# Kernel tuning notes

Hardware: AMD Instinct MI355X
Metric: run time of the kernel (lower is better)

The kernel has to match this reference:

```python
"""Hybrid chunk-causal streaming-encoder trunk (YOCO-style dual path).

Layers 0..N_A_LAYERS-1: pre-RMSNorm S5 diagonal state-space mixer (64 groups of 16
channels, each driving a 64-dim complex-diagonal MIMO state, ZOH discretised,
associative scan over positions, Re(C s) + D u, GELU, GLU), then a SwiGLU FFN.
After the last S5 layer (including its FFN) one shared K/V is computed: RMSNorm,
then a single projection to [K1 | K2 | V] with partial rotary on K1/K2.
Layers N_A_LAYERS..DEPTH-1: pre-RMSNorm differential attention (own queries Q1/Q2,
learned lambda, per-head RMSNorm, (1 - lambda_init) scale, output projection)
reading the shared K/V under the block-causal chunk mask, then a SwiGLU FFN.
Final RMSNorm.

Input  x: (BATCH, SEQ, D_MODEL) float32.  Output: (BATCH, SEQ, D_MODEL).
"""
import math
import jax, jax.numpy as jnp
from jax import lax

D_MODEL = 1024
BATCH = 1
SEQ = 16384
DEPTH = 2

CHUNK = 64
N_A_LAYERS = DEPTH // 2
N_B_LAYERS = DEPTH - N_A_LAYERS
SSM_GROUP = 16
N_GROUPS = D_MODEL // SSM_GROUP
SSM_STATE = 64
DT_MIN = 1e-3
DT_MAX = 1e-1
N_HEADS = 8
HEAD_DIM = 64
V_DIM = 2 * HEAD_DIM
ROT_DIM = HEAD_DIM // 4
ROPE_THETA = 500000.0
Q_BLOCK = 128
LAMBDA_INIT_STD = 0.1
FFN_HIDDEN = ((8 * D_MODEL + 3 * 256 - 1) // (3 * 256)) * 256
EPS = 1e-6


def rmsnorm(x, g):
    xf = x.astype(jnp.float32)
    xf = xf * lax.rsqrt(jnp.mean(xf * xf, axis=-1, keepdims=True) + EPS)
    return (xf * g.astype(jnp.float32)).astype(x.dtype)


def apply_partial_rope(x, pos):
    half = ROT_DIM // 2
    inv_freq = ROPE_THETA ** (-jnp.arange(half, dtype=jnp.float32) * 2.0 / ROT_DIM)
    ang = pos.astype(jnp.float32)[:, None] * inv_freq[None, :]
    cos = jnp.cos(ang)[None, :, None, :]
    sin = jnp.sin(ang)[None, :, None, :]
    xf = x.astype(jnp.float32)
    x1 = xf[..., :half]
    x2 = xf[..., half:ROT_DIM]
    rest = xf[..., ROT_DIM:]
    return jnp.concatenate([x1 * cos - x2 * sin, x2 * cos + x1 * sin, rest], axis=-1)


def swiglu(hn, w1, w3, w2):
    return (jax.nn.silu(hn @ w1) * (hn @ w3)) @ w2


def _cdiag_combine(e1, e2):
    a1r, a1i, b1r, b1i = e1
    a2r, a2i, b2r, b2i = e2
    return (a2r * a1r - a2i * a1i,
            a2r * a1i + a2i * a1r,
            a2r * b1r - a2i * b1i + b2r,
            a2r * b1i + a2i * b1r + b2i)


def s5_mixer(u, lam_re, lam_im, log_dt, b_re, b_im, c_re, c_im, d_skip, w_glu):
    f32 = jnp.float32
    bsz, L, _ = u.shape
    uf = u.astype(f32)
    lr, li = lam_re.astype(f32), lam_im.astype(f32)
    dt = jnp.exp(log_dt.astype(f32))[:, None]
    mag = jnp.exp(lr * dt)
    abar_re, abar_im = mag * jnp.cos(li * dt), mag * jnp.sin(li * dt)
    nr, ni = abar_re - 1.0, abar_im
    den = lr * lr + li * li
    fr = (nr * lr + ni * li) / den
    fi = (ni * lr - nr * li) / den
    br, bi = b_re.astype(f32), b_im.astype(f32)
    bb_re = fr[..., None] * br - fi[..., None] * bi
    bb_im = fr[..., None] * bi + fi[..., None] * br
    ug = uf.reshape(bsz, L, N_GROUPS, SSM_GROUP)
    bu_re = jnp.einsum('blgc,gpc->blgp', ug, bb_re)
    bu_im = jnp.einsum('blgc,gpc->blgp', ug, bb_im)
    a_re = jnp.broadcast_to(abar_re, bu_re.shape)
    a_im = jnp.broadcast_to(abar_im, bu_im.shape)
    _, _, s_re, s_im = lax.associative_scan(_cdiag_combine, (a_re, a_im, bu_re, bu_im), axis=1)
    y = (jnp.einsum('blgp,gcp->blgc', s_re, c_re.astype(f32))
         - jnp.einsum('blgp,gcp->blgc', s_im, c_im.astype(f32)))
    y = y.reshape(bsz, L, D_MODEL) + d_skip.astype(f32) * uf
    z = jax.nn.gelu(y)
    za, zb = jnp.split(z @ w_glu.astype(f32), 2, axis=-1)
    return (za * jax.nn.sigmoid(zb)).astype(u.dtype)


def shared_kv(h, kv_norm_g, w_kv, pos):
    bsz, L, _ = h.shape
    kv = rmsnorm(h, kv_norm_g) @ w_kv
    hk = N_HEADS * HEAD_DIM
    k1 = kv[..., :hk].reshape(bsz, L, N_HEADS, HEAD_DIM)
    k2 = kv[..., hk:2 * hk].reshape(bsz, L, N_HEADS, HEAD_DIM)
    v = kv[..., 2 * hk:].reshape(bsz, L, N_HEADS, V_DIM).astype(jnp.float32)
    return apply_partial_rope(k1, pos), apply_partial_rope(k2, pos), v


def diff_attention(hn, k1, k2, v, w_q, lq1, lk1, lq2, lk2, subln_g, w_o, lam_init, pos):
    f32 = jnp.float32
    bsz, L, _ = hn.shape
    hq = N_HEADS * HEAD_DIM
    q = hn @ w_q
    q1 = apply_partial_rope(q[..., :hq].reshape(bsz, L, N_HEADS, HEAD_DIM), pos)
    q2 = apply_partial_rope(q[..., hq:].reshape(bsz, L, N_HEADS, HEAD_DIM), pos)
    lam = (jnp.exp(jnp.sum(lq1.astype(f32) * lk1.astype(f32)))
           - jnp.exp(jnp.sum(lq2.astype(f32) * lk2.astype(f32))) + lam_init)
    nblk = L // Q_BLOCK
    q1b = q1.reshape(bsz, nblk, Q_BLOCK, N_HEADS, HEAD_DIM).transpose(1, 0, 2, 3, 4)
    q2b = q2.reshape(bsz, nblk, Q_BLOCK, N_HEADS, HEAD_DIM).transpose(1, 0, 2, 3, 4)
    qpos = pos.reshape(nblk, Q_BLOCK)
    k_chunk = pos // CHUNK
    scale = HEAD_DIM ** -0.5

    def block(args):
        q1c, q2c, qp = args
        mask = (k_chunk[None, :] <= (qp // CHUNK)[:, None])[None, None]
        s1 = jnp.einsum('bqhd,bkhd->bhqk', q1c, k1) * scale
        s2 = jnp.einsum('bqhd,bkhd->bhqk', q2c, k2) * scale
        p1 = jax.nn.softmax(jnp.where(mask, s1, -jnp.inf), axis=-1)
        p2 = jax.nn.softmax(jnp.where(mask, s2, -jnp.inf), axis=-1)
        return jnp.einsum('bhqk,bkhe->bqhe', p1 - lam * p2, v)

    o = lax.map(block, (q1b, q2b, qpos))
    o = o.transpose(1, 0, 2, 3, 4).reshape(bsz, L, N_HEADS, V_DIM)
    o = rmsnorm(o, subln_g) * (1.0 - lam_init)
    return o.reshape(bsz, L, N_HEADS * V_DIM).astype(hn.dtype) @ w_o


def setup_inputs(seed: int = 0) -> dict:
    key = jax.random.key(seed)
    ks = jax.random.split(key, 32)
    f32 = jnp.float32
    D, F, G, P, C = D_MODEL, FFN_HIDDEN, N_GROUPS, SSM_STATE, SSM_GROUP
    nrm = lambda k, shape, s: jax.random.normal(k, shape, f32) * s
    x = jax.random.normal(ks[0], (BATCH, SEQ, D), f32)
    norm_mix_g = 1.0 + nrm(ks[1], (DEPTH, D), 0.02)
    norm_ffn_g = 1.0 + nrm(ks[2], (DEPTH, D), 0.02)
    ffn_w1 = nrm(ks[3], (DEPTH, D, F), D ** -0.5)
    ffn_w3 = nrm(ks[4], (DEPTH, D, F), D ** -0.5)
    ffn_w2 = nrm(ks[5], (DEPTH, F, D), F ** -0.5)
    ssm_lam_re = -0.5 + nrm(ks[6], (N_A_LAYERS, G, P), 0.01)
    ssm_lam_im = math.pi * jnp.arange(P, dtype=f32)[None, None, :] + nrm(ks[7], (N_A_LAYERS, G, P), 0.01)
    ssm_log_dt = jax.random.uniform(ks[8], (N_A_LAYERS, G), f32, math.log(DT_MIN), math.log(DT_MAX))
    ssm_b_re = nrm(ks[9], (N_A_LAYERS, G, P, C), (0.5 / C) ** 0.5)
    ssm_b_im = nrm(ks[10], (N_A_LAYERS, G, P, C), (0.5 / C) ** 0.5)
    ssm_c_re = nrm(ks[11], (N_A_LAYERS, G, C, P), (0.5 / P) ** 0.5)
    ssm_c_im = nrm(ks[12], (N_A_LAYERS, G, C, P), (0.5 / P) ** 0.5)
    ssm_d = nrm(ks[13], (N_A_LAYERS, D), 1.0)
    ssm_w_glu = nrm(ks[14], (N_A_LAYERS, D, 2 * D), D ** -0.5)
    kv_norm_g = 1.0 + nrm(ks[15], (D,), 0.02)
    w_kv = nrm(ks[16], (D, 2 * N_HEADS * HEAD_DIM + N_HEADS * V_DIM), D ** -0.5)
    attn_w_q = nrm(ks[17], (N_B_LAYERS, D, 2 * N_HEADS * HEAD_DIM), D ** -0.5)
    attn_lq1 = nrm(ks[18], (N_B_LAYERS, HEAD_DIM), LAMBDA_INIT_STD)
    attn_lk1 = nrm(ks[19], (N_B_LAYERS, HEAD_DIM), LAMBDA_INIT_STD)
    attn_lq2 = nrm(ks[20], (N_B_LAYERS, HEAD_DIM), LAMBDA_INIT_STD)
    attn_lk2 = nrm(ks[21], (N_B_LAYERS, HEAD_DIM), LAMBDA_INIT_STD)
    attn_subln_g = 1.0 + nrm(ks[22], (N_B_LAYERS, V_DIM), 0.02)
    attn_w_o = nrm(ks[23], (N_B_LAYERS, N_HEADS * V_DIM, D), (N_HEADS * V_DIM) ** -0.5)
    final_norm_g = 1.0 + nrm(ks[24], (D,), 0.02)
    return {"x": x, "norm_mix_g": norm_mix_g, "norm_ffn_g": norm_ffn_g,
            "ffn_w1": ffn_w1, "ffn_w3": ffn_w3, "ffn_w2": ffn_w2,
            "ssm_lam_re": ssm_lam_re, "ssm_lam_im": ssm_lam_im, "ssm_log_dt": ssm_log_dt,
            "ssm_b_re": ssm_b_re, "ssm_b_im": ssm_b_im, "ssm_c_re": ssm_c_re, "ssm_c_im": ssm_c_im,
            "ssm_d": ssm_d, "ssm_w_glu": ssm_w_glu, "kv_norm_g": kv_norm_g, "w_kv": w_kv,
            "attn_w_q": attn_w_q, "attn_lq1": attn_lq1, "attn_lk1": attn_lk1,
            "attn_lq2": attn_lq2, "attn_lk2": attn_lk2, "attn_subln_g": attn_subln_g,
            "attn_w_o": attn_w_o, "final_norm_g": final_norm_g}


def reference(x, norm_mix_g, norm_ffn_g, ffn_w1, ffn_w3, ffn_w2,
              ssm_lam_re, ssm_lam_im, ssm_log_dt, ssm_b_re, ssm_b_im, ssm_c_re, ssm_c_im,
              ssm_d, ssm_w_glu, kv_norm_g, w_kv,
              attn_w_q, attn_lq1, attn_lk1, attn_lq2, attn_lk2, attn_subln_g, attn_w_o,
              final_norm_g):
    L = x.shape[1]
    pos = jnp.arange(L, dtype=jnp.int32)
    h = x
    k1 = k2 = v = None
    for l in range(DEPTH):
        hn = rmsnorm(h, norm_mix_g[l])
        if l < N_A_LAYERS:
            h = h + s5_mixer(hn, ssm_lam_re[l], ssm_lam_im[l], ssm_log_dt[l],
                             ssm_b_re[l], ssm_b_im[l], ssm_c_re[l], ssm_c_im[l],
                             ssm_d[l], ssm_w_glu[l])
        else:
            if l == N_A_LAYERS:
                k1, k2, v = shared_kv(h, kv_norm_g, w_kv, pos)
            j = l - N_A_LAYERS
            lam_init = 0.8 - 0.6 * math.exp(-0.3 * l)
            h = h + diff_attention(hn, k1, k2, v, attn_w_q[j], attn_lq1[j], attn_lk1[j],
                                   attn_lq2[j], attn_lk2[j], attn_subln_g[j], attn_w_o[j],
                                   lam_init, pos)
        h = h + swiglu(rmsnorm(h, norm_ffn_g[l]), ffn_w1[l], ffn_w3[l], ffn_w2[l])
    return rmsnorm(h, final_norm_g)
```

## Files before the change

kernel.hip:

```cpp
#include <hip/hip_runtime.h>
#include <hip/hip_cooperative_groups.h>
#include <stdint.h>
#include <string.h>
#include <stdio.h>
namespace cg = cooperative_groups;

typedef unsigned short bf16_t;
typedef short bf16x8 __attribute__((ext_vector_type(8)));
typedef float f32x16 __attribute__((ext_vector_type(16)));
typedef float f32x4 __attribute__((ext_vector_type(4)));
typedef float f32x2 __attribute__((ext_vector_type(2)));
typedef unsigned u32x4 __attribute__((ext_vector_type(4)));
typedef unsigned u32x2 __attribute__((ext_vector_type(2)));

#define L_SEQ 16384
#define DM 1024
#define FFN 2816
#define NTHREADS 512
#ifndef REP_ATTN
#define REP_ATTN 1
#endif
#ifndef REP_UP
#define REP_UP 1
#endif
#define REP_GLU 1
#define REP_KVQ 1
#define REP_S5 1
#define REP_SLOC 1
#define REP_PREP 1
#define LDS_BYTES 139280
#define EPSV 1e-6f
#define LAM_INIT 0.35550906759096927f
#define QSCALE 0.18033688011112042f

static constexpr size_t MiB = 1024ull * 1024ull;
static constexpr size_t OFF_WGLU = 0;
static constexpr size_t OFF_WUP0 = 4 * MiB;
static constexpr size_t OFF_WDN0 = 15 * MiB;
static constexpr size_t OFF_WKVQ = 20 * MiB + MiB / 2;
static constexpr size_t OFF_WO = 26 * MiB + MiB / 2;
static constexpr size_t OFF_WUP1 = 28 * MiB + MiB / 2;
static constexpr size_t OFF_WDN1 = 39 * MiB + MiB / 2;
static constexpr size_t OFF_SSQ = 45 * MiB;
static constexpr size_t OFF_A64 = 49 * MiB;
static constexpr size_t OFF_BAR = 49 * MiB + MiB / 2;
static constexpr size_t OFF_A = 50 * MiB;
static constexpr size_t OFF_HN0 = OFF_A;
static constexpr size_t OFF_Z = OFF_A + 32 * MiB;
static constexpr size_t OFF_ACT = OFF_A;
static constexpr size_t OFF_K1 = OFF_A;
static constexpr size_t OFF_K2 = OFF_A + 16 * MiB;
static constexpr size_t OFF_VT = OFF_A + 32 * MiB;
static constexpr size_t OFF_Q1 = OFF_A + 64 * MiB;
static constexpr size_t OFF_Q2 = OFF_A + 80 * MiB;
static constexpr size_t OFF_B = 146 * MiB;
static constexpr size_t OFF_KT = OFF_B;
static constexpr size_t OFF_W1 = OFF_B + 4 * MiB;
static constexpr size_t OFF_W3 = OFF_B + 20 * MiB;
static constexpr size_t OFF_SLOC = OFF_B + 36 * MiB;
static constexpr size_t OFF_SPREV = OFF_B + 44 * MiB;
static constexpr size_t OFF_HB = OFF_B;
static constexpr size_t OFF_ON = OFF_B + 32 * MiB;

struct WJob { const float* src; bf16_t* dst; const float* gain; int K; int N; int ldsrc; int col0; int mode; int rowoff; float scale; int tile0; int ntn; int pad; };

struct Params {
    const float *x, *norm_mix_g, *norm_ffn_g, *ffn_w1, *ffn_w3, *ffn_w2;
    const float *lam_re, *lam_im, *log_dt, *b_re, *b_im, *c_re, *c_im, *ssm_d, *w_glu;
    const float *kv_norm_g, *w_kv, *w_q, *lq1, *lk1, *lq2, *lk2, *subln_g, *w_o, *final_g;
    float* out;
    char* ws;
    WJob jobs[12];
    int njobs; int ntiles_w;
};

__device__ __forceinline__ int get_tid(int wave_s) { int t = wave_s * 64 + (int)__builtin_amdgcn_mbcnt_hi(~0u, __builtin_amdgcn_mbcnt_lo(~0u, 0u)); asm volatile("" : "+v"(t)); return t; }
__device__ __forceinline__ unsigned pk_bf16(float lo, float hi) { unsigned r; asm("v_cvt_pk_bf16_f32 %0, %1, %2" : "=v"(r) : "v"(lo), "v"(hi)); return r; }
__device__ __forceinline__ float bf_lo(unsigned u) { return __uint_as_float(u << 16); }
__device__ __forceinline__ float bf_hi(unsigned u) { return __uint_as_float(u & 0xffff0000u); }
__device__ __forceinline__ float fast_rcp(float x) { return __builtin_amdgcn_rcpf(x); }
__device__ __forceinline__ float fast_exp2(float x) { return __builtin_amdgcn_exp2f(x); }
__device__ __forceinline__ float sigmoidf_(float x) { return fast_rcp(1.0f + fast_exp2(-1.4426950408889634f * x)); }
__device__ __forceinline__ float gelu_tanh(float x) {
    const float u = 0.7978845608028654f * x * (1.0f + 0.044715f * x * x);
    return x * fast_rcp(1.0f + fast_exp2(-2.8853900817779268f * u));
}

struct Seg { const bf16_t* W; long wrs; long wkhi; const bf16_t* X; long xrs; long xkhi; };

struct TileCtx { int wn, wm, lane; };

template <class Epi>
__device__ __forceinline__ void gemm_tile(const int wave_s, char* lds, const Seg s0, const int nk0_, const Seg s1, const int nk1_, Epi& epi,
                                          const bool pro_done = false, const bool has_next = false, const Seg nx = Seg{nullptr, 0, 0, nullptr, 0, 0}) {
    int tid = get_tid(wave_s);
    const int lane = tid & 63;
    const int wn = wave_s >> 2, wm = wave_s & 3;
    const int lr = lane & 31, h = lane >> 5;
    const int nk0 = nk0_ * 2, nk1 = nk1_ * 2, nk = nk0 + nk1;
    const int cch = (lane & 3) ^ ((lane >> 4) & 3);
    const int row0 = wave_s * 32 + (lane >> 2);
    f32x16 acc[4][2];
#pragma unroll
    for (int a = 0; a < 4; ++a)
#pragma unroll
        for (int b = 0; b < 2; ++b)
#pragma unroll
            for (int r = 0; r < 16; ++r) acc[a][b][r] = 0.f;
    auto issue = [&](int t) {
        const bool first = t < nk0;
        const bf16_t* W = first ? s0.W : s1.W; const bf16_t* X = first ? s0.X : s1.X;
        const long wrs = first ? s0.wrs : s1.wrs, xrs = first ? s0.xrs : s1.xrs;
        const long wkhi = first ? s0.wkhi : s1.wkhi, xkhi = first ? s0.xkhi : s1.xkhi;
        const int kt = first ? t : t - nk0;
        const long kc = kt * 2 + (cch >> 1);
        const bf16_t* wp = W + (long)row0 * wrs + kc * wkhi + (cch & 1) * 8;
        const bf16_t* xp = X + (long)row0 * xrs + kc * xkhi + (cch & 1) * 8;
        char* st = lds + (t & 3) * 32768 + wave_s * 2048;
        __builtin_amdgcn_global_load_lds((const unsigned*)wp, (__attribute__((address_space(3))) unsigned*)(st), 16, 0, 0);
        __builtin_amdgcn_global_load_lds((const unsigned*)(wp + 16 * wrs), (__attribute__((address_space(3))) unsigned*)(st + 1024), 16, 0, 0);
        __builtin_amdgcn_global_load_lds((const unsigned*)xp, (__attribute__((address_space(3))) unsigned*)(st + 16384), 16, 0, 0);
        __builtin_amdgcn_global_load_lds((const unsigned*)(xp + 16 * xrs), (__attribute__((address_space(3))) unsigned*)(st + 16384 + 1024), 16, 0, 0);
    };
    const int sw = (lr >> 2) & 3;
    const int aoff = (wn * 128 + lr) * 64, boff = 16384 + (wm * 64 + lr) * 64;
    const int ch0 = ((0 + h) ^ sw) << 4, ch1 = ((2 + h) ^ sw) << 4;
    bf16x8 a0[4], b0[2], a1[4], b1[2];
    epi.pre(wm, lane, wn);
    if (!pro_done) { issue(0); issue(1); issue(2); issue(3); }
    asm volatile("s_waitcnt vmcnt(12)" ::: "memory");
    __builtin_amdgcn_s_barrier(); asm volatile("" ::: "memory");
#pragma unroll
    for (int nb = 0; nb < 4; ++nb) a0[nb] = *(const bf16x8*)(lds + aoff + nb * 2048 + ch0);
#pragma unroll
    for (int mb = 0; mb < 2; ++mb) b0[mb] = *(const bf16x8*)(lds + boff + mb * 2048 + ch0);
    for (int t = 0; t < nk; ++t) {
        const char* st = lds + (t & 3) * 32768;
#pragma unroll
        for (int nb = 0; nb < 4; ++nb) a1[nb] = *(const bf16x8*)(st + aoff + nb * 2048 + ch1);
#pragma unroll
        for (int mb = 0; mb < 2; ++mb) b1[mb] = *(const bf16x8*)(st + boff + mb * 2048 + ch1);
#pragma unroll
        for (int nb = 0; nb < 4; ++nb)
#pragma unroll
            for (int mb = 0; mb < 2; ++mb) acc[nb][mb] = __builtin_amdgcn_mfma_f32_32x32x16_bf16(a0[nb], b0[mb], acc[nb][mb], 0, 0, 0);
        const int rem = nk - 1 - t;
        if (rem >= 3) asm volatile("s_waitcnt vmcnt(8)" ::: "memory");
        else if (rem == 2) asm volatile("s_waitcnt vmcnt(4)" ::: "memory");
        else asm volatile("s_waitcnt vmcnt(0)" ::: "memory");
        asm volatile("s_waitcnt lgkmcnt(0)" ::: "memory");
        __builtin_amdgcn_s_barrier(); asm volatile("" ::: "memory");
        if (t + 4 < nk) issue(t + 4);
        if (t + 1 < nk) {
            const char* sn = lds + ((t + 1) & 3) * 32768;
#pragma unroll
            for (int nb = 0; nb < 4; ++nb) a0[nb] = *(const bf16x8*)(sn + aoff + nb * 2048 + ch0);
#pragma unroll
            for (int mb = 0; mb < 2; ++mb) b0[mb] = *(const bf16x8*)(sn + boff + mb * 2048 + ch0);
        }
#pragma unroll
        for (int nb = 0; nb < 4; ++nb)
#pragma unroll
            for (int mb = 0; mb < 2; ++mb) acc[nb][mb] = __builtin_amdgcn_mfma_f32_32x32x16_bf16(a1[nb], b1[mb], acc[nb][mb], 0, 0, 0);
    }
    if (has_next) {
#pragma unroll
        for (int t = 0; t < 4; ++t) {
            const long kc = t * 2 + (cch >> 1);
            const bf16_t* wp = nx.W + (long)row0 * nx.wrs + kc * nx.wkhi + (cch & 1) * 8;
            const bf16_t* xp = nx.X + (long)row0 * nx.xrs + kc * nx.xkhi + (cch & 1) * 8;
            char* st = lds + t * 32768 + wave_s * 2048;
            __builtin_amdgcn_global_load_lds((const unsigned*)wp, (__attribute__((address_space(3))) unsigned*)(st), 16, 0, 0);
            __builtin_amdgcn_global_load_lds((const unsigned*)(wp + 16 * nx.wrs), (__attribute__((address_space(3))) unsigned*)(st + 1024), 16, 0, 0);
            __builtin_amdgcn_global_load_lds((const unsigned*)xp, (__attribute__((address_space(3))) unsigned*)(st + 16384), 16, 0, 0);
            __builtin_amdgcn_global_load_lds((const unsigned*)(xp + 16 * nx.xrs), (__attribute__((address_space(3))) unsigned*)(st + 16384 + 1024), 16, 0, 0);
        }
    }
    TileCtx c; c.wn = wn; c.wm = wm; c.lane = lane;
    epi(acc, c);
}

template <int NPART>
__device__ __forceinline__ float rstd_from(const float* ssq, int token) {
    float v[NPART];
#pragma unroll
    for (int i = 0; i < NPART; ++i) v[i] = ssq[(size_t)i * L_SEQ + token];
    float s = 0.f;
#pragma unroll
    for (int i = 0; i < NPART; ++i) s += v[i];
    return rsqrtf(s * (1.0f / DM) + EPSV);
}

__device__ __forceinline__ u32x4 widen8(u32x2 A, u32x2 B) {
    const auto r0 = __builtin_amdgcn_permlane32_swap(A[0], B[0], false, false);
    const auto r1 = __builtin_amdgcn_permlane32_swap(A[1], B[1], false, false);
    u32x4 o; o[0] = r0[0]; o[1] = r1[0]; o[2] = r0[1]; o[3] = r1[1]; return o;
}

struct EpiSloc {
    float* dst;
    __device__ __forceinline__ void pre(int, int, int) {}
    __device__ __forceinline__ void operator()(f32x16 (&acc)[4][2], const TileCtx& c) const {
        if (c.wn != 0) return;
        const int lr = c.lane & 31, h = c.lane >> 5;
#pragma unroll
        for (int mb = 0; mb < 2; ++mb) { const int m = c.wm * 64 + mb * 32 + lr;
#pragma unroll
            for (int nb = 0; nb < 4; ++nb)
#pragma unroll
                for (int rq = 0; rq < 4; ++rq) { const int n = nb * 32 + rq * 8 + 4 * h;
                    f32x4 v = {acc[nb][mb][4 * rq], acc[nb][mb][4 * rq + 1], acc[nb][mb][4 * rq + 2], acc[nb][mb][4 * rq + 3]};
                    *(f32x4*)(dst + m * 132 + n) = v; } }
    }
};

struct EpiS5 {
    const bf16_t* hn0; const float* dskip; bf16_t* z; int g; int n0;
    __device__ __forceinline__ void pre(int, int, int) {}
    __device__ __forceinline__ void operator()(f32x16 (&acc)[4][2], const TileCtx& c) const {
        const int lr = c.lane & 31, h = c.lane >> 5;
#pragma unroll
        for (int mb = 0; mb < 2; ++mb) { const int j = c.wm * 64 + mb * 32 + lr;
            u32x2 uu[16], zz[16];
#pragma unroll
            for (int q = 0; q < 16; ++q) { const int n = n0 + c.wn * 128 + (q >> 2) * 32 + (q & 3) * 8 + 4 * h; uu[q] = *(const u32x2*)(hn0 + (size_t)g * 262144 + (size_t)j * 1024 + n); }
            asm volatile("" ::: "memory");
#pragma unroll
            for (int q = 0; q < 16; ++q) { const int nb = q >> 2, rq = q & 3; const int n = n0 + c.wn * 128 + nb * 32 + rq * 8 + 4 * h; const int t = n >> 4, cc = n & 15;
                const size_t off = (size_t)g * 262144 + (size_t)(j * 64 + t) * 16 + cc; const f32x4 d4 = *(const f32x4*)(dskip + g * 16 + cc);
                const float y0 = acc[nb][mb][4 * rq] + d4[0] * bf_lo(uu[q][0]), y1 = acc[nb][mb][4 * rq + 1] + d4[1] * bf_hi(uu[q][0]);
                const float y2 = acc[nb][mb][4 * rq + 2] + d4[2] * bf_lo(uu[q][1]), y3 = acc[nb][mb][4 * rq + 3] + d4[3] * bf_hi(uu[q][1]);
                zz[q][0] = pk_bf16(gelu_tanh(y0), gelu_tanh(y1)); zz[q][1] = pk_bf16(gelu_tanh(y2), gelu_tanh(y3)); (void)off; }
#pragma unroll
            for (int q = 0; q < 16; q += 2) { const int n = n0 + c.wn * 128 + (q >> 2) * 32 + (q & 3) * 8 + 8 * h;
                *(u32x4*)(z + (size_t)g * 262144 + (size_t)(j * 64 + (n >> 4)) * 16 + (n & 15)) = widen8(zz[q], zz[q + 1]); }
            asm volatile("" ::: "memory"); }
    }
};

struct EpiGlu {
    const float* x; float* out; bf16_t* hb; float* ssq; int n0, m0;
    __device__ __forceinline__ void pre(int, int, int) {}
    __device__ __forceinline__ void operator()(f32x16 (&acc)[4][2], const TileCtx& c) const {
        const int lr = c.lane & 31, h = c.lane >> 5;
#pragma unroll
        for (int mb = 0; mb < 2; ++mb) { const int m = m0 + c.wm * 64 + mb * 32 + lr; float s = 0.f;
            const size_t rowoff = (size_t)m * DM + ((n0 + c.wn * 128) >> 1) + 4 * h;
            f32x4 xv[8]; u32x2 pkk[8];
#pragma unroll
            for (int q = 0; q < 8; ++q) xv[q] = *(const f32x4*)(x + rowoff + (q >> 1) * 16 + (q & 1) * 8);
            asm volatile("" ::: "memory");
#pragma unroll
            for (int q = 0; q < 8; ++q) { const int nb = q >> 1, rg = q & 1; const size_t off = rowoff + nb * 16 + rg * 8; f32x4 o;
#pragma unroll
                for (int e = 0; e < 4; ++e) { o[e] = xv[q][e] + acc[nb][mb][rg * 8 + e] * sigmoidf_(acc[nb][mb][rg * 8 + 4 + e]); s += o[e] * o[e]; }
                *(f32x4*)(out + off) = o; pkk[q][0] = pk_bf16(o[0], o[1]); pkk[q][1] = pk_bf16(o[2], o[3]); }
#pragma unroll
            for (int q = 0; q < 8; q += 2) *(u32x4*)(hb + (size_t)m * DM + ((n0 + c.wn * 128) >> 1) + (q >> 1) * 16 + 8 * h) = widen8(pkk[q], pkk[q + 1]);
            asm volatile("" ::: "memory");
            s += __shfl_xor(s, 32);
            if (h == 0) ssq[(size_t)((n0 >> 8) * 2 + c.wn) * L_SEQ + m] = s; }
    }
};

template <int NPART> struct EpiUp {
    const float* ssq; bf16_t* act; int n0, m0; float rsv[2];
    __device__ __forceinline__ void pre(int wm, int lane, int) {
#pragma unroll
        for (int mb = 0; mb < 2; ++mb) rsv[mb] = rstd_from<NPART>(ssq, m0 + wm * 64 + mb * 32 + (lane & 31)); }
    __device__ __forceinline__ void operator()(f32x16 (&acc)[4][2], const TileCtx& c) const {
        const int lr = c.lane & 31, h = c.lane >> 5;
#pragma unroll
        for (int mb = 0; mb < 2; ++mb) { const int m = m0 + c.wm * 64 + mb * 32 + lr; const float rs = rsv[mb];
#pragma unroll
            for (int nb = 0; nb < 4; ++nb) { u32x2 pk[2];
#pragma unroll
                for (int rg = 0; rg < 2; ++rg) { float o[4];
#pragma unroll
                    for (int e = 0; e < 4; ++e) { const float a = acc[nb][mb][rg * 8 + e] * rs, b = acc[nb][mb][rg * 8 + 4 + e] * rs; o[e] = a * sigmoidf_(a) * b; }
                    pk[rg][0] = pk_bf16(o[0], o[1]); pk[rg][1] = pk_bf16(o[2], o[3]); }
                *(u32x4*)(act + (size_t)m * FFN + ((n0 + c.wn * 128 + nb * 32) >> 1) + 8 * h) = widen8(pk[0], pk[1]); } }
    }
};

struct EpiRes {
    float* out; bf16_t* hb; float* ssq; int n0, m0;
    __device__ __forceinline__ void pre(int, int, int) {}
    __device__ __forceinline__ void operator()(f32x16 (&acc)[4][2], const TileCtx& c) const {
        const int lr = c.lane & 31, h = c.lane >> 5;
#pragma unroll
        for (int mb = 0; mb < 2; ++mb) { const int m = m0 + c.wm * 64 + mb * 32 + lr; float s = 0.f;
            const size_t rowoff = (size_t)m * DM + n0 + c.wn * 128 + 4 * h;
#pragma unroll
            for (int np = 0; np < 2; ++np) {
                f32x4 o[8];
#pragma unroll
                for (int q = 0; q < 8; ++q) o[q] = *(const f32x4*)(out + rowoff + (np * 2 + (q >> 2)) * 32 + (q & 3) * 8);
                asm volatile("" ::: "memory");
#pragma unroll
                for (int q = 0; q < 8; ++q) { const int nb = np * 2 + (q >> 2), rq = q & 3; const size_t off = rowoff + nb * 32 + rq * 8;
#pragma unroll
                    for (int e = 0; e < 4; ++e) { o[q][e] += acc[nb][mb][4 * rq + e]; s += o[q][e] * o[q][e]; }
                    *(f32x4*)(out + off) = o[q]; }
                if (hb) {
#pragma unroll
                    for (int q = 0; q < 8; q += 2) { u32x2 A, B; A[0] = pk_bf16(o[q][0], o[q][1]); A[1] = pk_bf16(o[q][2], o[q][3]); B[0] = pk_bf16(o[q + 1][0], o[q + 1][1]); B[1] = pk_bf16(o[q + 1][2], o[q + 1][3]);
                        *(u32x4*)(hb + (size_t)m * DM + n0 + c.wn * 128 + (np * 2 + (q >> 2)) * 32 + (q & 3) * 8 + 8 * h) = widen8(A, B); } }
                asm volatile("" ::: "memory");
            }
            s += __shfl_xor(s, 32);
            if (h == 0) ssq[(size_t)((n0 >> 8) * 2 + c.wn) * L_SEQ + m] = s; }
    }
};

struct EpiKvq {
    const float* ssq; char* ws; char* ldsb; int n0, m0; float rsv[2];
    __device__ __forceinline__ void pre(int wm, int lane, int) {
#pragma unroll
        for (int mb = 0; mb < 2; ++mb) rsv[mb] = rstd_from<8>(ssq, m0 + wm * 64 + mb * 32 + (lane & 31)); }
    __device__ __forceinline__ void operator()(f32x16 (&acc)[4][2], const TileCtx& c) const {
        const int lr = c.lane & 31, h = c.lane >> 5;
        const bool isV = (n0 >= 1024 && n0 < 2048);
#pragma unroll
        for (int mb = 0; mb < 2; ++mb) { const int m = m0 + c.wm * 64 + mb * 32 + lr; const float rs = rsv[mb];
            if (isV) {
                const int ml = c.wm * 64 + mb * 32 + lr;
                const int mp = (ml & ~12) | ((ml & 4) << 1) | ((ml & 8) >> 1);
#pragma unroll
                for (int nb = 0; nb < 4; ++nb)
#pragma unroll
                    for (int r = 0; r < 16; ++r) { const int nl = c.wn * 128 + nb * 32 + (r & 3) + 8 * (r >> 2) + 4 * h;
                        *(bf16_t*)(ldsb + nl * 528 + mp * 2) = (bf16_t)(pk_bf16(acc[nb][mb][r] * rs, 0.f) & 0xffffu); }
            } else {
                size_t base; int nl;
                if (n0 < 512) { base = OFF_K1; nl = n0; } else if (n0 < 1024) { base = OFF_K2; nl = n0 - 512; } else if (n0 < 2560) { base = OFF_Q1; nl = n0 - 2048; } else { base = OFF_Q2; nl = n0 - 2560; }
                bf16_t* dst = (bf16_t*)(ws + base);
                float cs[4], sn[4];
#pragma unroll
                for (int e = 0; e < 4; ++e) { const int i = 4 * h + e;
                    const float invf = (i == 0) ? 1.0f : (i == 1) ? 0.19391188f : (i == 2) ? 0.037601817f : (i == 3) ? 0.0072914392f : (i == 4) ? 0.0014142136f : (i == 5) ? 0.00027423282f : (i == 6) ? 5.3176997e-05f : 1.0311653e-05f;
                    const float ang = (float)m * invf; double rev = (double)ang * 0.15915494309189535; rev -= rint(rev); const float fr = (float)rev;
                    cs[e] = __builtin_amdgcn_cosf(fr); sn[e] = __builtin_amdgcn_sinf(fr); }
#pragma unroll
                for (int nb = 0; nb < 4; ++nb) {
                    const int nn = nl + c.wn * 128 + nb * 32; const int head = nn >> 6, d0 = nn & 63;
                    float v[16];
#pragma unroll
                    for (int r = 0; r < 16; ++r) v[r] = acc[nb][mb][r] * rs;
                    if (d0 == 0) {
#pragma unroll
                        for (int e = 0; e < 4; ++e) { const float x1 = v[e], x2 = v[4 + e]; v[e] = x1 * cs[e] - x2 * sn[e]; v[4 + e] = x2 * cs[e] + x1 * sn[e]; }
                    }
#pragma unroll
                    for (int rq = 0; rq < 4; rq += 2) { u32x2 A, B; A[0] = pk_bf16(v[4 * rq], v[4 * rq + 1]); A[1] = pk_bf16(v[4 * rq + 2], v[4 * rq + 3]);
                        B[0] = pk_bf16(v[4 * rq + 4], v[4 * rq + 5]); B[1] = pk_bf16(v[4 * rq + 6], v[4 * rq + 7]);
                        *(u32x4*)(dst + ((size_t)head * L_SEQ + m) * 64 + d0 + rq * 8 + 8 * h) = widen8(A, B); }
                }
            } }
        if (isV) {
            __syncthreads();
            bf16_t* vt = (bf16_t*)(ws + OFF_VT) + (size_t)(n0 - 1024) * L_SEQ + m0;
            const int tid = c.wn * 256 + c.wm * 64 + c.lane;
#pragma unroll
            for (int i = 0; i < 16; ++i) { const int q = tid + 512 * i, row = q >> 5, c16 = q & 31;
                const u32x4 v = *(const u32x4*)(ldsb + row * 528 + c16 * 16);
                *(u32x4*)(vt + (size_t)row * L_SEQ + c16 * 8) = v; }
            __syncthreads();
        }
    }
};

__device__ __forceinline__ void s5_tables(const int wave_s, const Params& p, int g, char* lds) {
    f32x2* apow = (f32x2*)lds;
    f32x2* bb = apow + 65 * 64;
    f32x2* cc = bb + 1024;
    f32x2* zf = cc + 1024;
    int tid = get_tid(wave_s); asm volatile("" : "+v"(tid));
    const float dt = expf(p.log_dt[g]);
    for (int e = tid; e < 65 * 64; e += NTHREADS) {
        const int lag = e >> 6, pp = e & 63;
        const float lr = p.lam_re[g * 64 + pp], li = p.lam_im[g * 64 + pp];
        const float mag = expf(lr * dt * (float)lag);
        double rev = (double)li * (double)dt * (double)lag * 0.15915494309189535; rev -= rint(rev);
        const float fr = (float)rev;
        f32x2 v; v[0] = mag * __builtin_amdgcn_cosf(fr); v[1] = mag * __builtin_amdgcn_sinf(fr); apow[e] = v;
    }
    if (tid < 64) {
        const float lr = p.lam_re[g * 64 + tid], li = p.lam_im[g * 64 + tid];
        const float em1 = expm1f(lr * dt);
        double rev = (double)li * (double)dt * 0.15915494309189535; const double rh = rev * 0.5; rev -= rint(rev);
        const double rh2 = rh - rint(rh);
        const float cth = __builtin_amdgcn_cosf((float)rev), sth = __builtin_amdgcn_sinf((float)rev), shalf = __builtin_amdgcn_sinf((float)rh2);
        const float nr = em1 * cth - 2.0f * shalf * shalf, ni = (1.0f + em1) * sth;
        const float den = lr * lr + li * li;
        f32x2 f; f[0] = (nr * lr + ni * li) / den; f[1] = (ni * lr - nr * li) / den; zf[tid] = f;
    }
    __syncthreads();
    for (int e = tid; e < 1024; e += NTHREADS) {
        const int pp = e >> 4;
        const float br = p.b_re[(size_t)g * 1024 + e], bi = p.b_im[(size_t)g * 1024 + e];
        const f32x2 f = zf[pp]; f32x2 v; v[0] = f[0] * br - f[1] * bi; v[1] = f[0] * bi + f[1] * br; bb[e] = v;
        f32x2 cv; cv[0] = p.c_re[(size_t)g * 1024 + e]; cv[1] = p.c_im[(size_t)g * 1024 + e]; cc[e] = cv;
    }
    __syncthreads();
    bf16_t* kt = (bf16_t*)(p.ws + OFF_KT) + (size_t)g * 127 * 256;
    bf16_t* w1 = (bf16_t*)(p.ws + OFF_W1) + (size_t)g * 128 * 1024;
    bf16_t* w3 = (bf16_t*)(p.ws + OFF_W3) + (size_t)g * 1024 * 128;
    {
        const int pg = tid & 63, lg = tid >> 6, c = pg >> 2, c2 = (pg & 3) * 4;
        float acc[8][4];
#pragma unroll
        for (int l = 0; l < 8; ++l)
#pragma unroll
            for (int k = 0; k < 4; ++k) acc[l][k] = 0.f;
        for (int pp = 0; pp < 64; ++pp) {
            const f32x2 cv = cc[c * 64 + pp];
            float cbr[4], cbi[4];
#pragma unroll
            for (int k = 0; k < 4; ++k) { const f32x2 bv = bb[pp * 16 + c2 + k]; cbr[k] = cv[0] * bv[0] - cv[1] * bv[1]; cbi[k] = cv[0] * bv[1] + cv[1] * bv[0]; }
#pragma unroll
            for (int l = 0; l < 8; ++l) { const f32x2 a = apow[(lg * 8 + l) * 64 + pp];
#pragma unroll
                for (int k = 0; k < 4; ++k) acc[l][k] += cbr[k] * a[0] - cbi[k] * a[1]; }
        }
#pragma unroll
        for (int l = 0; l < 8; ++l) { u32x2 o; o[0] = pk_bf16(acc[l][0], acc[l][1]); o[1] = pk_bf16(acc[l][2], acc[l][3]);
// ... 249 lines not shown
        const unsigned old = xb_add(&bar[XB_XSUB(x)], 1u);
        const unsigned gen = old / nloc;
        if (old + 1u == (gen + 1u) * nloc) {
            __builtin_amdgcn_fence(__ATOMIC_RELEASE, "agent");
            asm volatile("s_waitcnt vmcnt(0)" ::: "memory");
            const unsigned og = xb_add(&bar[XB_TOP], 1u);
            const unsigned tg = og / nx;
            if (og + 1u == (tg + 1u) * nx) xb_add(&bar[XB_TOPGEN], 1u);
            else while (xb_ld(&bar[XB_TOPGEN]) == tg) __builtin_amdgcn_s_sleep(1);
            __builtin_amdgcn_fence(__ATOMIC_ACQUIRE, "agent");
            xb_add(&bar[XB_XGEN(x)], 1u);
            asm volatile("s_waitcnt vmcnt(0)" ::: "memory");
        } else {
            while (xb_ld(&bar[XB_XGEN(x)]) == gen) __builtin_amdgcn_s_sleep(1);
            __builtin_amdgcn_fence(__ATOMIC_ACQUIRE, "agent");
            asm volatile("s_waitcnt vmcnt(0)" ::: "memory");
        }
    }
    __syncthreads();
}

__device__ __forceinline__ bool tile_map(int r, int bid, int nb, int NT, int& nt, int& mt) {
    if (nb == 256) {
        const int x = bid & 7, li = bid >> 3, q = li + 32 * r;
        if (q >= 8 * NT) return false;
        const int mi = q & 3, rest = q >> 2, mg = rest / NT;
        nt = rest - mg * NT; mt = x * 8 + mg * 4 + mi; return true;
    }
    const int t = bid + r * nb; if (t >= NT * 64) return false;
    nt = t % NT; mt = t / NT; return true;
}

__global__ void __launch_bounds__(NTHREADS) mega(const Params p) {
    __shared__ __attribute__((aligned(16))) char lds[LDS_BYTES];
    cg::grid_group grid = cg::this_grid();
    const int wave_s = __builtin_amdgcn_readfirstlane((int)(threadIdx.x >> 6));
    const int nb = gridDim.x, bid = blockIdx.x;
    char* ws = p.ws;
    bf16_t* hn0 = (bf16_t*)(ws + OFF_HN0);
    bf16_t* hb = (bf16_t*)(ws + OFF_HB);
    float* ssq0 = (float*)(ws + OFF_SSQ);
    float* ssq1 = ssq0 + 16 * L_SEQ; float* ssq2 = ssq1 + 16 * L_SEQ; float* ssq3 = ssq2 + 16 * L_SEQ;
    const Seg nul = {nullptr, 0, 0, nullptr, 0, 0};
    unsigned* bar = (unsigned*)(ws + OFF_BAR);
    volatile unsigned* xst = (volatile unsigned*)(lds + LDS_BYTES - 16);
    if (get_tid(wave_s) == 0) xb_add(&bar[XB_XCNT(xb_xcc_id())], 1u);
    grid.sync();
    if (get_tid(wave_s) == 0) {
        const unsigned x = xb_xcc_id(); unsigned cnt = 0u, mine = 1u;
        for (unsigned j = 0; j < 16; ++j) { const unsigned c = xb_ld(&bar[XB_XCNT(j)]); cnt += (c > 0u) ? 1u : 0u; if (j == x) mine = c; }
        xst[0] = mine ? mine : 1u; xst[1] = cnt ? cnt : 1u; xst[2] = x;
    }
    __syncthreads();

    { const int nwork = p.ntiles_w + 256;
      for (int rep = 0; rep < REP_PREP; ++rep) {
          if (nb >= 128) {
              if (bid < 64) s5_tables(wave_s, p, bid, lds);
              else for (int it = bid - 64; it < 256; it += nb - 64) rms0_item(wave_s, p, it);
          } else {
              for (int it = bid; it < 64 + nwork; it += nb) { if (it < 64) s5_tables(wave_s, p, it, lds); else if (it < 64 + p.ntiles_w) wtile(wave_s, p, it - 64, lds); else rms0_item(wave_s, p, it - 64 - p.ntiles_w); }
          }
      } }
    gbar(wave_s, bar, xst);
    if (nb >= 128 && bid >= 64) for (int it = bid - 64; it < p.ntiles_w; it += nb - 64) wtile(wave_s, p, it, lds);
    for (int rep = 0; rep < REP_SLOC; ++rep)
    for (int g = bid; g < 64; g += nb) {
        Seg s = {(const bf16_t*)(ws + OFF_W1) + (size_t)g * 128 * 1024, 1024, 16, hn0 + (size_t)g * 262144, 1024, 16};
        EpiSloc e = {(float*)lds};
        gemm_tile(wave_s, lds, s, 16, nul, 0, e);
        __syncthreads();
        {
            const int lane_ = get_tid(wave_s) & 63, w_ = wave_s;
            const f32x2 a = ((const f32x2*)(ws + OFF_A64))[g * 64 + lane_];
            const float* sl = (const float*)lds + (w_ * 32) * 132;
            float sr = 0.f, si = 0.f;
#pragma unroll
            for (int j = 0; j < 32; ++j) { const float xr = sl[j * 132 + lane_], xi = sl[j * 132 + 64 + lane_]; const float nr = a[0] * sr - a[1] * si + xr, ni = a[0] * si + a[1] * sr + xi; sr = nr; si = ni; }
            f32x2* carry = (f32x2*)(lds + 135168);
            { f32x2 c; c[0] = sr; c[1] = si; carry[w_ * 64 + lane_] = c; }
            float pr = a[0], pi = a[1];
#pragma unroll
            for (int q = 0; q < 5; ++q) { const float nr = pr * pr - pi * pi, ni = 2.f * pr * pi; pr = nr; pi = ni; }
            __syncthreads();
            sr = 0.f; si = 0.f;
            for (int v = 0; v < w_; ++v) { const f32x2 c = carry[v * 64 + lane_]; const float nr = pr * sr - pi * si + c[0], ni = pr * si + pi * sr + c[1]; sr = nr; si = ni; }
            bf16_t* sp = (bf16_t*)(ws + OFF_SPREV) + (size_t)g * 256 * 128 + (size_t)(w_ * 32) * 128;
#pragma unroll
            for (int j = 0; j < 32; ++j) {
                sp[j * 128 + lane_] = (bf16_t)(pk_bf16(sr, 0.f) & 0xffffu); sp[j * 128 + 64 + lane_] = (bf16_t)(pk_bf16(si, 0.f) & 0xffffu);
                const float xr = sl[j * 132 + lane_], xi = sl[j * 132 + 64 + lane_];
                const float nr = a[0] * sr - a[1] * si + xr, ni = a[0] * si + a[1] * sr + xi; sr = nr; si = ni;
            }
        }
        __syncthreads();
    }
    gbar(wave_s, bar, xst);
    for (int rep = 0; rep < REP_S5; ++rep)
    for (int t0 = bid; t0 < 256; t0 += nb) {
        const int t = (nb == 256) ? ((t0 & 7) * 32 + (t0 >> 3)) : t0;
        const int g = t >> 2, i = 3 - (t & 3);
        const bf16_t* sprev = (const bf16_t*)(ws + OFF_SPREV) + (size_t)g * 256 * 128;
        Seg s0 = {(const bf16_t*)(ws + OFF_KT) + (size_t)g * 127 * 256 + 63 * 256 + (size_t)(i * 256) * 16, 16, -256, hn0 + (size_t)g * 262144, 1024, 16};
        Seg s1 = {(const bf16_t*)(ws + OFF_W3) + (size_t)g * 1024 * 128 + (size_t)(i * 256) * 128, 128, 16, sprev, 128, 16};
        EpiS5 e = {hn0, p.ssm_d, (bf16_t*)(ws + OFF_Z), g, i * 256};
        gemm_tile(wave_s, lds, s0, 4 * (i + 1), s1, 2, e);
    }
    gbar(wave_s, bar, xst);
    for (int rep = 0; rep < REP_GLU; ++rep)
    for (int r = 0, nt, mt; tile_map(r, bid, nb, 8, nt, mt); ++r) {
        Seg s = {(const bf16_t*)(ws + OFF_WGLU) + (size_t)nt * 256 * DM, DM, 16, (const bf16_t*)(ws + OFF_Z) + (size_t)mt * 256 * 16, 16, 262144};
        EpiGlu e = {p.x, p.out, hb, ssq0, nt * 256, mt * 256};
        gemm_tile(wave_s, lds, s, 16, nul, 0, e);
    }
    gbar(wave_s, bar, xst);
#pragma unroll
    for (int layer = 0; layer < 2; ++layer) {
        if (layer == 1) {
            for (int rep = 0; rep < REP_KVQ; ++rep) {
                int nt = 0, mt = 0; bool have = tile_map(0, bid, nb, 12, nt, mt), pro = false;
                for (int r = 0; have; ++r) {
                    int nnt = 0, nmt = 0; const bool hn = tile_map(r + 1, bid, nb, 12, nnt, nmt);
                    Seg s = {(const bf16_t*)(ws + OFF_WKVQ) + (size_t)nt * 256 * DM, DM, 16, hb + (size_t)mt * 256 * DM, DM, 16};
                    Seg sn = {(const bf16_t*)(ws + OFF_WKVQ) + (size_t)nnt * 256 * DM, DM, 16, hb + (size_t)nmt * 256 * DM, DM, 16};
                    const bool curV = (nt >= 4 && nt < 8);
                    EpiKvq e = {ssq1, ws, lds, nt * 256, mt * 256, {0.f, 0.f}};
                    gemm_tile(wave_s, lds, s, 16, nul, 0, e, pro, hn && !curV, sn);
                    pro = hn && !curV; nt = nnt; mt = nmt; have = hn;
                }
            }
            gbar(wave_s, bar, xst);
            {
                float a1 = 0.f, a2 = 0.f;
                for (int i = 0; i < 64; ++i) { a1 += p.lq1[i] * p.lk1[i]; a2 += p.lq2[i] * p.lk2[i]; }
                const float lam = expf(a1) - expf(a2) + LAM_INIT;
                for (int rep = 0; rep < REP_ATTN; ++rep)
                for (int it = bid; it < 1024; it += nb) {
                    const int head = it & 7, r = it >> 3, rnd = r >> 5, j = r & 31;
                    const int qb = (rnd == 0) ? 127 - j : (rnd == 1) ? 64 + j : (rnd == 2) ? 63 - j : j;
                    attn_item(wave_s, p, head, qb, lam, lds);
                }
            }
            gbar(wave_s, bar, xst);
            for (int r = 0, nt, mt; tile_map(r, bid, nb, 4, nt, mt); ++r) {
                Seg s = {(const bf16_t*)(ws + OFF_WO) + (size_t)nt * 256 * DM, DM, 16, (const bf16_t*)(ws + OFF_ON) + (size_t)mt * 256 * DM, DM, 16};
                EpiRes e = {p.out, hb, ssq2, nt * 256, mt * 256};
                gemm_tile(wave_s, lds, s, 16, nul, 0, e);
            }
            gbar(wave_s, bar, xst);
        }
        {
            const bf16_t* wup = (const bf16_t*)(ws + (layer ? OFF_WUP1 : OFF_WUP0));
            for (int rep = 0; rep < REP_UP; ++rep) {
                int nt = 0, mt = 0; bool have = tile_map(0, bid, nb, 22, nt, mt), pro = false;
                for (int r = 0; have; ++r) {
                    int nnt = 0, nmt = 0; const bool hn = tile_map(r + 1, bid, nb, 22, nnt, nmt);
                    Seg s = {wup + (size_t)nt * 256 * DM, DM, 16, hb + (size_t)mt * 256 * DM, DM, 16};
                    Seg sn = {wup + (size_t)nnt * 256 * DM, DM, 16, hb + (size_t)nmt * 256 * DM, DM, 16};
                    if (layer == 0) { EpiUp<16> e = {ssq0, (bf16_t*)(ws + OFF_ACT), nt * 256, mt * 256, {0.f, 0.f}}; gemm_tile(wave_s, lds, s, 16, nul, 0, e, pro, hn, sn); }
                    else { EpiUp<8> e = {ssq2, (bf16_t*)(ws + OFF_ACT), nt * 256, mt * 256, {0.f, 0.f}}; gemm_tile(wave_s, lds, s, 16, nul, 0, e, pro, hn, sn); }
                    pro = hn; nt = nnt; mt = nmt; have = hn;
                }
            }
        }
        gbar(wave_s, bar, xst);
        {
            const bf16_t* wdn = (const bf16_t*)(ws + (layer ? OFF_WDN1 : OFF_WDN0));
            for (int r = 0, nt, mt; tile_map(r, bid, nb, 4, nt, mt); ++r) {
                Seg s = {wdn + (size_t)nt * 256 * FFN, FFN, 16, (const bf16_t*)(ws + OFF_ACT) + (size_t)mt * 256 * FFN, FFN, 16};
                EpiRes e = {p.out, layer ? (bf16_t*)nullptr : hb, layer ? ssq3 : ssq1, nt * 256, mt * 256};
                gemm_tile(wave_s, lds, s, FFN / 64, nul, 0, e);
            }
        }
        gbar(wave_s, bar, xst);
    }
    {
        const int lane = get_tid(wave_s) & 63, wid = wave_s;
        for (int row = bid * 8 + wid; row < L_SEQ; row += nb * 8) {
            float s = 0.f;
            for (int i = 0; i < 8; ++i) s += ssq3[(size_t)i * L_SEQ + row];
            const float rs = rsqrtf(s * (1.0f / DM) + EPSV);
#pragma unroll
            for (int i = 0; i < 4; ++i) { const size_t off = (size_t)row * DM + lane * 4 + 256 * i;
                f32x4 v = *(const f32x4*)(p.out + off); const f32x4 g = *(const f32x4*)(p.final_g + lane * 4 + 256 * i);
                v[0] *= rs * g[0]; v[1] *= rs * g[1]; v[2] *= rs * g[2]; v[3] *= rs * g[3]; *(f32x4*)(p.out + off) = v; }
        }
    }
}

static void add_job(Params& P, int& nt, const float* src, bf16_t* dst, const float* gain, int K, int N, int ld, int col0, int mode, int rowoff, float scale) {
    WJob& J = P.jobs[P.njobs++];
    J.src = src; J.dst = dst; J.gain = gain; J.K = K; J.N = N; J.ldsrc = ld; J.col0 = col0; J.mode = mode; J.rowoff = rowoff; J.scale = scale; J.tile0 = nt; J.ntn = N / 256; J.pad = 0;
    nt += (K / 64) * (N / 256);
}

extern "C" void kernel_launch(void* const* d_in, const int* in_sizes, int n_in, void* d_out, int out_size, void* d_ws, size_t ws_size, hipStream_t stream) {
    Params P; memset(&P, 0, sizeof(P));
    P.x = (const float*)d_in[0]; P.norm_mix_g = (const float*)d_in[1]; P.norm_ffn_g = (const float*)d_in[2];
    P.ffn_w1 = (const float*)d_in[3]; P.ffn_w3 = (const float*)d_in[4]; P.ffn_w2 = (const float*)d_in[5];
    P.lam_re = (const float*)d_in[6]; P.lam_im = (const float*)d_in[7]; P.log_dt = (const float*)d_in[8];
    P.b_re = (const float*)d_in[9]; P.b_im = (const float*)d_in[10]; P.c_re = (const float*)d_in[11]; P.c_im = (const float*)d_in[12];
    P.ssm_d = (const float*)d_in[13]; P.w_glu = (const float*)d_in[14]; P.kv_norm_g = (const float*)d_in[15]; P.w_kv = (const float*)d_in[16];
    P.w_q = (const float*)d_in[17]; P.lq1 = (const float*)d_in[18]; P.lk1 = (const float*)d_in[19]; P.lq2 = (const float*)d_in[20]; P.lk2 = (const float*)d_in[21];
    P.subln_g = (const float*)d_in[22]; P.w_o = (const float*)d_in[23]; P.final_g = (const float*)d_in[24];
    P.out = (float*)d_out; P.ws = (char*)d_ws;
    char* ws = (char*)d_ws; int nt = 0;
    const size_t FW = (size_t)DM * FFN;
    add_job(P, nt, P.w_glu, (bf16_t*)(ws + OFF_WGLU), nullptr, DM, 1024, 2048, 0, 1, 0, 1.0f);
    add_job(P, nt, P.w_glu, (bf16_t*)(ws + OFF_WGLU), nullptr, DM, 1024, 2048, 1024, 2, 0, 1.0f);
    add_job(P, nt, P.ffn_w1, (bf16_t*)(ws + OFF_WUP0), P.norm_ffn_g, DM, FFN, FFN, 0, 1, 0, 1.0f);
    add_job(P, nt, P.ffn_w3, (bf16_t*)(ws + OFF_WUP0), P.norm_ffn_g, DM, FFN, FFN, 0, 2, 0, 1.0f);
    add_job(P, nt, P.ffn_w2, (bf16_t*)(ws + OFF_WDN0), nullptr, FFN, DM, DM, 0, 0, 0, 1.0f);
    add_job(P, nt, P.w_kv, (bf16_t*)(ws + OFF_WKVQ), P.kv_norm_g, DM, 2048, 2048, 0, 0, 0, 1.0f);
    add_job(P, nt, P.w_q, (bf16_t*)(ws + OFF_WKVQ), P.norm_mix_g + DM, DM, 1024, 1024, 0, 0, 2048, QSCALE);
    add_job(P, nt, P.w_o, (bf16_t*)(ws + OFF_WO), nullptr, DM, DM, DM, 0, 0, 0, 1.0f);
    add_job(P, nt, P.ffn_w1 + FW, (bf16_t*)(ws + OFF_WUP1), P.norm_ffn_g + DM, DM, FFN, FFN, 0, 1, 0, 1.0f);
    add_job(P, nt, P.ffn_w3 + FW, (bf16_t*)(ws + OFF_WUP1), P.norm_ffn_g + DM, DM, FFN, FFN, 0, 2, 0, 1.0f);
    add_job(P, nt, P.ffn_w2 + FW, (bf16_t*)(ws + OFF_WDN1), nullptr, FFN, DM, DM, 0, 0, 0, 1.0f);
    P.ntiles_w = nt;
    static int grid_blocks = 0;
    if (!grid_blocks) {
        int dev = 0, cus = 0, per_cu = 0;
        hipGetDevice(&dev);
        hipDeviceGetAttribute(&cus, hipDeviceAttributeMultiprocessorCount, dev);
        hipOccupancyMaxActiveBlocksPerMultiprocessor(&per_cu, mega, NTHREADS, 0);
        if (per_cu < 1) per_cu = 1;
        grid_blocks = cus * 1;
    }
    hipMemsetAsync(ws + OFF_BAR, 0, 16384, stream);
    void* args[] = {&P};
    hipError_t e = hipLaunchCooperativeKernel((void*)mega, dim3(grid_blocks), dim3(NTHREADS), args, 0, stream);
    if (e != hipSuccess) fprintf(stderr, "cooperative launch failed: %s (grid %d)\n", hipGetErrorString(e), grid_blocks);
}
```

Baseline: 2.080 ms.

## Split FFN up-projection tail tiles into half-height tiles to balance 256 blocks

Adds an MB template parameter to the GEMM tile so it can compute 256x128 tiles. With 256 blocks, the up-projection loop stops after five full tiles per block, and the remaining tiles are split into halves spread across all blocks. The aim is to cut the tail-wave imbalance of the 22x64 tile grid. It adds an extra tile prologue without prefetch and depends on a hard-coded tile mapping for nb==256.

```diff
diff --git a/kernel.hip b/kernel.hip
--- a/kernel.hip
+++ b/kernel.hip
@@ -90,7 +90,7 @@
 
 struct TileCtx { int wn, wm, lane; };
 
-template <class Epi>
+template <int MB = 2, class Epi>
 __device__ __forceinline__ void gemm_tile(const int wave_s, char* lds, const Seg s0, const int nk0_, const Seg s1, const int nk1_, Epi& epi,
                                           const bool pro_done = false, const bool has_next = false, const Seg nx = Seg{nullptr, 0, 0, nullptr, 0, 0}) {
     int tid = get_tid(wave_s);
@@ -99,12 +99,12 @@
     const int lr = lane & 31, h = lane >> 5;
     const int nk0 = nk0_ * 2, nk1 = nk1_ * 2, nk = nk0 + nk1;
     const int cch = (lane & 3) ^ ((lane >> 4) & 3);
-    const int row0 = wave_s * 32 + (lane >> 2);
-    f32x16 acc[4][2];
+    const int row0 = wave_s * 32 + (lane >> 2), rowx = wave_s * (16 * MB) + (lane >> 2);
+    f32x16 acc[4][MB];
 #pragma unroll
     for (int a = 0; a < 4; ++a)
 #pragma unroll
-        for (int b = 0; b < 2; ++b)
+        for (int b = 0; b < MB; ++b)
 #pragma unroll
             for (int r = 0; r < 16; ++r) acc[a][b][r] = 0.f;
     auto issue = [&](int t) {
@@ -115,39 +115,39 @@
         const int kt = first ? t : t - nk0;
         const long kc = kt * 2 + (cch >> 1);
         const bf16_t* wp = W + (long)row0 * wrs + kc * wkhi + (cch & 1) * 8;
-        const bf16_t* xp = X + (long)row0 * xrs + kc * xkhi + (cch & 1) * 8;
+        const bf16_t* xp = X + (long)rowx * xrs + kc * xkhi + (cch & 1) * 8;
         char* st = lds + (t & 3) * 32768 + wave_s * 2048;
+        char* sx = lds + (t & 3) * 32768 + 16384 + wave_s * (1024 * MB);
         __builtin_amdgcn_global_load_lds((const unsigned*)wp, (__attribute__((address_space(3))) unsigned*)(st), 16, 0, 0);
         __builtin_amdgcn_global_load_lds((const unsigned*)(wp + 16 * wrs), (__attribute__((address_space(3))) unsigned*)(st + 1024), 16, 0, 0);
-        __builtin_amdgcn_global_load_lds((const unsigned*)xp, (__attribute__((address_space(3))) unsigned*)(st + 16384), 16, 0, 0);
-        __builtin_amdgcn_global_load_lds((const unsigned*)(xp + 16 * xrs), (__attribute__((address_space(3))) unsigned*)(st + 16384 + 1024), 16, 0, 0);
+        __builtin_amdgcn_global_load_lds((const unsigned*)xp, (__attribute__((address_space(3))) unsigned*)(sx), 16, 0, 0);
+        if (MB == 2) __builtin_amdgcn_global_load_lds((const unsigned*)(xp + 16 * xrs), (__attribute__((address_space(3))) unsigned*)(sx + 1024), 16, 0, 0);
     };
     const int sw = (lr >> 2) & 3;
-    const int aoff = (wn * 128 + lr) * 64, boff = 16384 + (wm * 64 + lr) * 64;
+    const int aoff = (wn * 128 + lr) * 64, boff = 16384 + (wm * (32 * MB) + lr) * 64;
     const int ch0 = ((0 + h) ^ sw) << 4, ch1 = ((2 + h) ^ sw) << 4;
-    bf16x8 a0[4], b0[2], a1[4], b1[2];
+    bf16x8 a0[4], b0[MB], a1[4], b1[MB];
     epi.pre(wm, lane, wn);
     if (!pro_done) { issue(0); issue(1); issue(2); issue(3); }
-    asm volatile("s_waitcnt vmcnt(12)" ::: "memory");
+    if (MB == 2) asm volatile("s_waitcnt vmcnt(12)" ::: "memory"); else asm volatile("s_waitcnt vmcnt(9)" ::: "memory");
     __builtin_amdgcn_s_barrier(); asm volatile("" ::: "memory");
 #pragma unroll
     for (int nb = 0; nb < 4; ++nb) a0[nb] = *(const bf16x8*)(lds + aoff + nb * 2048 + ch0);
 #pragma unroll
-    for (int mb = 0; mb < 2; ++mb) b0[mb] = *(const bf16x8*)(lds + boff + mb * 2048 + ch0);
+    for (int mb = 0; mb < MB; ++mb) b0[mb] = *(const bf16x8*)(lds + boff + mb * 2048 + ch0);
     for (int t = 0; t < nk; ++t) {
         const char* st = lds + (t & 3) * 32768;
 #pragma unroll
         for (int nb = 0; nb < 4; ++nb) a1[nb] = *(const bf16x8*)(st + aoff + nb * 2048 + ch1);
 #pragma unroll
-        for (int mb = 0; mb < 2; ++mb) b1[mb] = *(const bf16x8*)(st + boff + mb * 2048 + ch1);
+        for (int mb = 0; mb < MB; ++mb) b1[mb] = *(const bf16x8*)(st + boff + mb * 2048 + ch1);
 #pragma unroll
         for (int nb = 0; nb < 4; ++nb)
 #pragma unroll
-            for (int mb = 0; mb < 2; ++mb) acc[nb][mb] = __builtin_amdgcn_mfma_f32_32x32x16_bf16(a0[nb], b0[mb], acc[nb][mb], 0, 0, 0);
+            for (int mb = 0; mb < MB; ++mb) acc[nb][mb] = __builtin_amdgcn_mfma_f32_32x32x16_bf16(a0[nb], b0[mb], acc[nb][mb], 0, 0, 0);
         const int rem = nk - 1 - t;
-        if (rem >= 3) asm volatile("s_waitcnt vmcnt(8)" ::: "memory");
-        else if (rem == 2) asm volatile("s_waitcnt vmcnt(4)" ::: "memory");
-        else asm volatile("s_waitcnt vmcnt(0)" ::: "memory");
+        if (MB == 2) { if (rem >= 3) asm volatile("s_waitcnt vmcnt(8)" ::: "memory"); else if (rem == 2) asm volatile("s_waitcnt vmcnt(4)" ::: "memory"); else asm volatile("s_waitcnt vmcnt(0)" ::: "memory"); }
+        else { if (rem >= 3) asm volatile("s_waitcnt vmcnt(6)" ::: "memory"); else if (rem == 2) asm volatile("s_waitcnt vmcnt(3)" ::: "memory"); else asm volatile("s_waitcnt vmcnt(0)" ::: "memory"); }
         asm volatile("s_waitcnt lgkmcnt(0)" ::: "memory");
         __builtin_amdgcn_s_barrier(); asm volatile("" ::: "memory");
         if (t + 4 < nk) issue(t + 4);
@@ -156,19 +156,19 @@
 #pragma unroll
             for (int nb = 0; nb < 4; ++nb) a0[nb] = *(const bf16x8*)(sn + aoff + nb * 2048 + ch0);
 #pragma unroll
-            for (int mb = 0; mb < 2; ++mb) b0[mb] = *(const bf16x8*)(sn + boff + mb * 2048 + ch0);
+            for (int mb = 0; mb < MB; ++mb) b0[mb] = *(const bf16x8*)(sn + boff + mb * 2048 + ch0);
         }
 #pragma unroll
         for (int nb = 0; nb < 4; ++nb)
 #pragma unroll
-            for (int mb = 0; mb < 2; ++mb) acc[nb][mb] = __builtin_amdgcn_mfma_f32_32x32x16_bf16(a1[nb], b1[mb], acc[nb][mb], 0, 0, 0);
-    }
-    if (has_next) {
+            for (int mb = 0; mb < MB; ++mb) acc[nb][mb] = __builtin_amdgcn_mfma_f32_32x32x16_bf16(a1[nb], b1[mb], acc[nb][mb], 0, 0, 0);
+    }
+    if (MB == 2 && has_next) {
 #pragma unroll
         for (int t = 0; t < 4; ++t) {
             const long kc = t * 2 + (cch >> 1);
             const bf16_t* wp = nx.W + (long)row0 * nx.wrs + kc * nx.wkhi + (cch & 1) * 8;
-            const bf16_t* xp = nx.X + (long)row0 * nx.xrs + kc * nx.xkhi + (cch & 1) * 8;
+            const bf16_t* xp = nx.X + (long)rowx * nx.xrs + kc * nx.xkhi + (cch & 1) * 8;
             char* st = lds + t * 32768 + wave_s * 2048;
             __builtin_amdgcn_global_load_lds((const unsigned*)wp, (__attribute__((address_space(3))) unsigned*)(st), 16, 0, 0);
             __builtin_amdgcn_global_load_lds((const unsigned*)(wp + 16 * nx.wrs), (__attribute__((address_space(3))) unsigned*)(st + 1024), 16, 0, 0);
@@ -263,15 +263,15 @@
     }
 };
 
-template <int NPART> struct EpiUp {
-    const float* ssq; bf16_t* act; int n0, m0; float rsv[2];
+template <int NPART, int MB = 2> struct EpiUp {
+    const float* ssq; bf16_t* act; int n0, m0; float rsv[MB];
     __device__ __forceinline__ void pre(int wm, int lane, int) {
 #pragma unroll
-        for (int mb = 0; mb < 2; ++mb) rsv[mb] = rstd_from<NPART>(ssq, m0 + wm * 64 + mb * 32 + (lane & 31)); }
-    __device__ __forceinline__ void operator()(f32x16 (&acc)[4][2], const TileCtx& c) const {
+        for (int mb = 0; mb < MB; ++mb) rsv[mb] = rstd_from<NPART>(ssq, m0 + wm * (32 * MB) + mb * 32 + (lane & 31)); }
+    __device__ __forceinline__ void operator()(f32x16 (&acc)[4][MB], const TileCtx& c) const {
         const int lr = c.lane & 31, h = c.lane >> 5;
 #pragma unroll
-        for (int mb = 0; mb < 2; ++mb) { const int m = m0 + c.wm * 64 + mb * 32 + lr; const float rs = rsv[mb];
+        for (int mb = 0; mb < MB; ++mb) { const int m = m0 + c.wm * (32 * MB) + mb * 32 + lr; const float rs = rsv[mb];
 #pragma unroll
             for (int nb = 0; nb < 4; ++nb) { u32x2 pk[2];
 #pragma unroll
@@ -827,14 +827,23 @@
         {
             const bf16_t* wup = (const bf16_t*)(ws + (layer ? OFF_WUP1 : OFF_WUP0));
             for (int rep = 0; rep < REP_UP; ++rep) {
+                const int nfull = (nb == 256) ? 5 : (1 << 30);
                 int nt = 0, mt = 0; bool have = tile_map(0, bid, nb, 22, nt, mt), pro = false;
-                for (int r = 0; have; ++r) {
-                    int nnt = 0, nmt = 0; const bool hn = tile_map(r + 1, bid, nb, 22, nnt, nmt);
+                for (int r = 0; have && r < nfull; ++r) {
+                    int nnt = 0, nmt = 0; const bool hn = tile_map(r + 1, bid, nb, 22, nnt, nmt) && (r + 1 < nfull);
                     Seg s = {wup + (size_t)nt * 256 * DM, DM, 16, hb + (size_t)mt * 256 * DM, DM, 16};
                     Seg sn = {wup + (size_t)nnt * 256 * DM, DM, 16, hb + (size_t)nmt * 256 * DM, DM, 16};
                     if (layer == 0) { EpiUp<16> e = {ssq0, (bf16_t*)(ws + OFF_ACT), nt * 256, mt * 256, {0.f, 0.f}}; gemm_tile(wave_s, lds, s, 16, nul, 0, e, pro, hn, sn); }
                     else { EpiUp<8> e = {ssq2, (bf16_t*)(ws + OFF_ACT), nt * 256, mt * 256, {0.f, 0.f}}; gemm_tile(wave_s, lds, s, 16, nul, 0, e, pro, hn, sn); }
                     pro = hn; nt = nnt; mt = nmt; have = hn;
+                }
+                if (nb == 256) {
+                    const int x = bid & 7, li = bid >> 3, q = 160 + (li & 15), half = li >> 4;
+                    const int mi = q & 3, rest = q >> 2, mg = rest / 22, hnt = rest - mg * 22, hmt = x * 8 + mg * 4 + mi;
+                    const int hm0 = hmt * 256 + half * 128;
+                    Seg s = {wup + (size_t)hnt * 256 * DM, DM, 16, hb + (size_t)hm0 * DM, DM, 16};
+                    if (layer == 0) { EpiUp<16, 1> e = {ssq0, (bf16_t*)(ws + OFF_ACT), hnt * 256, hm0, {0.f}}; gemm_tile<1>(wave_s, lds, s, 16, nul, 0, e); }
+                    else { EpiUp<8, 1> e = {ssq2, (bf16_t*)(ws + OFF_ACT), hnt * 256, hm0, {0.f}}; gemm_tile<1>(wave_s, lds, s, 16, nul, 0, e); }
                 }
             }
         }
```

Measured after the change: 2.052 ms. About the same (-1.4%).
